# Optimization experiments

Measured on AMD Instinct MI355X. Metric: run time of the kernel, lower is better.

Reference implementation:

```python
"""Hybrid bidirectional encoder trunk (2 layers) applied to two request batches with shared weights.

Per layer (pre-RMSNorm everywhere, Conformer-style macaron):
  x = x + 1/2 * SwiGLU_1(RMSNorm(x))
  u = RMSNorm(x); z = u @ W_in   (one combined projection partitioned among all mixers + branch gates)
    A: short gated conv     y_A = B * conv3(C * x_A)                (512 ch)
    B: multi-scale pooling  y_B = scale * G_g(mean_w(p) - p)          (4 groups x 128, w = 2,4,8,16)
    C: GQA, QK-norm, 2-D axial rotary over the token grid (8 q heads, 2 kv heads, d=64)
    D: differential attention, QK-norm, partial rotary theta=5e5  (4 heads, q/k 2x64, v 128)
    merged = sum_n sigmoid(gate_n(u)) * (y_n @ W_branch_n);  x = x + merged @ W_out
  x = x + 1/2 * SwiGLU_2(RMSNorm(x))
Inputs: x_prompt (BATCH, SEQ, D_MODEL), x_sample (DEC_BATCH, DEC_SEQ, D_MODEL), stacked per-layer weights.
Outputs: (y_prompt (BATCH, SEQ, D_MODEL), y_sample (DEC_BATCH, DEC_SEQ, D_MODEL)).
"""
import math
import jax, jax.numpy as jnp
from jax import lax
import numpy as np

D_MODEL = 1024
BATCH = 4
SEQ = 8192
DEPTH = 2
DEC_BATCH = 16
DEC_SEQ = 2048

GRID_W = 64
HEAD_DIM = 64
D_FF = 2816
N_BRANCH = 4
BRANCH_W = 512
CONV_W = BRANCH_W
POOL_W = BRANCH_W
POOL_WINDOWS = (2, 4, 8, 16)
POOL_GROUP = POOL_W // 4
GQA_HEADS = 8
GQA_KV = 2
GQA_GROUP = GQA_HEADS // GQA_KV
DIFF_HEADS = 4
DIFF_V = 2 * HEAD_DIM
AXIAL_THETA = 10000.0
ROPE_THETA = 500000.0
ROPE_DIM = HEAD_DIM // 4
Q_BLOCK = 128
EPS = 1e-6
IN_SIZES = (CONV_W, CONV_W, CONV_W, POOL_W,
            GQA_HEADS * HEAD_DIM, GQA_KV * HEAD_DIM, GQA_KV * HEAD_DIM,
            DIFF_HEADS * 2 * HEAD_DIM, DIFF_HEADS * 2 * HEAD_DIM, DIFF_HEADS * DIFF_V,
            N_BRANCH * D_MODEL)
IN_W = sum(IN_SIZES)


def rms_norm(x, g):
    xf = x.astype(jnp.float32)
    y = xf * lax.rsqrt(jnp.mean(xf * xf, axis=-1, keepdims=True) + EPS)
    return (y * g.astype(jnp.float32)).astype(x.dtype)


def swiglu(x, g, w_in, w_out):
    h = rms_norm(x, g) @ w_in
    a, b = jnp.split(h, 2, axis=-1)
    return (jax.nn.silu(a) * b) @ w_out


def rope(x, pos, theta):
    n = x.shape[-1]
    half = n // 2
    freqs = jnp.exp(-math.log(theta) * jnp.arange(half, dtype=jnp.float32) * (2.0 / n))
    ang = pos.astype(jnp.float32)[:, None] * freqs[None, :]
    shp = (ang.shape[0],) + (1,) * (x.ndim - 3) + (half,)
    cos = jnp.cos(ang).reshape(shp)
    sin = jnp.sin(ang).reshape(shp)
    xf = x.astype(jnp.float32)
    x1, x2 = xf[..., :half], xf[..., half:]
    return jnp.concatenate([x1 * cos - x2 * sin, x2 * cos + x1 * sin], axis=-1).astype(x.dtype)


def axial_rope(x, row, col):
    half = HEAD_DIM // 2
    return jnp.concatenate([rope(x[..., :half], row, AXIAL_THETA),
                            rope(x[..., half:], col, AXIAL_THETA)], axis=-1)


def partial_rope(x, pos):
    return jnp.concatenate([rope(x[..., :ROPE_DIM], pos, ROPE_THETA), x[..., ROPE_DIM:]], axis=-1)


def short_conv(xin, b_gate, c_gate, w):
    z = c_gate * xin
    zp = jnp.pad(z, ((0, 0), (1, 1), (0, 0)))
    y = w[0] * zp[:, :-2] + w[1] * zp[:, 1:-1] + w[2] * zp[:, 2:]
    return b_gate * y


def pool_mixer(p, w, scale):
    B, S, _ = p.shape
    t = jnp.arange(S)
    pf = p.astype(jnp.float32)
    cs = jnp.concatenate([jnp.zeros((B, 1, POOL_W), jnp.float32), jnp.cumsum(pf, axis=1)], axis=1)
    outs = []
    for gi, win in enumerate(POOL_WINDOWS):
        lo = jnp.clip(t - win // 2, 0, S)
        hi = jnp.clip(t - win // 2 + win, 0, S)
        c = cs[..., gi * POOL_GROUP:(gi + 1) * POOL_GROUP]
        s = jnp.take(c, hi, axis=1) - jnp.take(c, lo, axis=1)
        cnt = (hi - lo).astype(jnp.float32)[:, None]
        outs.append(s / cnt - pf[..., gi * POOL_GROUP:(gi + 1) * POOL_GROUP])
    m = jnp.stack(outs, axis=2).astype(p.dtype)
    y = jnp.einsum('bsgc,gcd->bsgd', m, w).reshape(B, S, POOL_W)
    return y * scale


def gqa_attention(q, k, v, q_norm, k_norm, row, col):
    B, S, _ = q.shape
    q = axial_rope(rms_norm(q.reshape(B, S, GQA_HEADS, HEAD_DIM), q_norm), row, col)
    k = axial_rope(rms_norm(k.reshape(B, S, GQA_KV, HEAD_DIM), k_norm), row, col)
    v = v.reshape(B, S, GQA_KV, HEAD_DIM)
    nb = S // Q_BLOCK
    qb = q.reshape(B, nb, Q_BLOCK, GQA_KV, GQA_GROUP, HEAD_DIM).transpose(1, 0, 2, 3, 4, 5)
    scale = HEAD_DIM ** -0.5

    def block(qi):
        s = jnp.einsum('bqkgd,bskd->bkgqs', qi, k).astype(jnp.float32) * scale
        pr = jax.nn.softmax(s, axis=-1).astype(v.dtype)
        return jnp.einsum('bkgqs,bskd->bqkgd', pr, v)

    o = lax.map(block, qb)
    return o.transpose(1, 0, 2, 3, 4, 5).reshape(B, S, GQA_HEADS * HEAD_DIM)


def diff_attention(q, k, v, q_norm, k_norm, lam_vec, out_norm, lambda_init, pos):
    B, S, _ = q.shape
    q = partial_rope(rms_norm(q.reshape(B, S, DIFF_HEADS, 2, HEAD_DIM), q_norm), pos)
    k = partial_rope(rms_norm(k.reshape(B, S, DIFF_HEADS, 2, HEAD_DIM), k_norm), pos)
    v = v.reshape(B, S, DIFF_HEADS, DIFF_V)
    lv = lam_vec.astype(jnp.float32)
    lam = jnp.exp(jnp.sum(lv[0] * lv[1])) - jnp.exp(jnp.sum(lv[2] * lv[3])) + lambda_init
    nb = S // Q_BLOCK
    qb = q.reshape(B, nb, Q_BLOCK, DIFF_HEADS, 2, HEAD_DIM).transpose(1, 0, 2, 3, 4, 5)
    scale = HEAD_DIM ** -0.5

    def block(qi):
        s = jnp.einsum('bqhcd,bshcd->bhcqs', qi, k).astype(jnp.float32) * scale
        pr = jax.nn.softmax(s, axis=-1)
        a = (pr[:, :, 0] - lam * pr[:, :, 1]).astype(v.dtype)
        return jnp.einsum('bhqs,bshe->bqhe', a, v)

    o = lax.map(block, qb)
    o = o.transpose(1, 0, 2, 3, 4).reshape(B, S, DIFF_HEADS, DIFF_V)
    o = rms_norm(o, out_norm) * (1.0 - lambda_init)
    return o.reshape(B, S, DIFF_HEADS * DIFF_V)


def mixer(h, layer_idx, mix_norm, w_in, b_gate, conv_w, pool_w, pool_scale,
          attn_q_norm, attn_k_norm, diff_q_norm, diff_k_norm, diff_lambda, diff_out_norm,
          w_branch, w_out, row, col, pos):
    B, S, _ = h.shape
    u = rms_norm(h, mix_norm)
    z = u @ w_in
    offs = np.cumsum(IN_SIZES)[:-1].tolist()
    a_x, a_b, a_c, p_in, cq, ck, cv, dq, dk, dv, g = jnp.split(z, offs, axis=-1)
    lambda_init = 0.8 - 0.6 * math.exp(-0.3 * layer_idx)
    branches = (
        short_conv(a_x, a_b, a_c, conv_w),
        pool_mixer(p_in, pool_w, pool_scale),
        gqa_attention(cq, ck, cv, attn_q_norm, attn_k_norm, row, col),
        diff_attention(dq, dk, dv, diff_q_norm, diff_k_norm, diff_lambda, diff_out_norm, lambda_init, pos),
    )
    gates = jax.nn.sigmoid(g + b_gate).reshape(B, S, N_BRANCH, D_MODEL)
    merged = gates[:, :, 0] * (branches[0] @ w_branch[0])
    for n in range(1, N_BRANCH):
        merged = merged + gates[:, :, n] * (branches[n] @ w_branch[n])
    return merged @ w_out


def trunk(x, ffn1_norm, ffn1_w_in, ffn1_w_out, mix_norm, w_in, b_gate, conv_w, pool_w, pool_scale,
          attn_q_norm, attn_k_norm, diff_q_norm, diff_k_norm, diff_lambda, diff_out_norm,
          w_branch, w_out, ffn2_norm, ffn2_w_in, ffn2_w_out):
    S = x.shape[1]
    rows = S // GRID_W
    row = jnp.repeat(jnp.arange(rows), GRID_W)
    col = jnp.tile(jnp.arange(GRID_W), rows)
    pos = jnp.arange(S)
    for i in range(DEPTH):
        x = x + 0.5 * swiglu(x, ffn1_norm[i], ffn1_w_in[i], ffn1_w_out[i])
        x = x + mixer(x, i, mix_norm[i], w_in[i], b_gate[i], conv_w[i], pool_w[i], pool_scale[i],
                      attn_q_norm[i], attn_k_norm[i], diff_q_norm[i], diff_k_norm[i],
                      diff_lambda[i], diff_out_norm[i], w_branch[i], w_out[i], row, col, pos)
        x = x + 0.5 * swiglu(x, ffn2_norm[i], ffn2_w_in[i], ffn2_w_out[i])
    return x


def setup_inputs(seed: int = 0) -> dict:
    key = jax.random.key(seed)
    ks = jax.random.split(key, 24)
    f32 = jnp.float32

    def nrm(k, shape, scale):
        return jax.random.normal(k, shape, f32) * scale

    def gain(k, shape):
        return 1.0 + 0.05 * jax.random.normal(k, shape, f32)

    L, D, F = DEPTH, D_MODEL, D_FF
    return {
        "x_prompt": nrm(ks[0], (BATCH, SEQ, D), 1.0),
        "x_sample": nrm(ks[1], (DEC_BATCH, DEC_SEQ, D), 1.0),
        "ffn1_norm": gain(ks[2], (L, D)),
        "ffn1_w_in": nrm(ks[3], (L, D, 2 * F), D ** -0.5),
        "ffn1_w_out": nrm(ks[4], (L, F, D), F ** -0.5),
        "mix_norm": gain(ks[5], (L, D)),
        "w_in": nrm(ks[6], (L, D, IN_W), D ** -0.5),
        "b_gate": nrm(ks[7], (L, N_BRANCH * D), 0.01),
        "conv_w": nrm(ks[8], (L, 3, CONV_W), 3 ** -0.5),
        "pool_w": nrm(ks[9], (L, 4, POOL_GROUP, POOL_GROUP), POOL_GROUP ** -0.5),
        "pool_scale": 0.5 + 0.05 * jax.random.normal(ks[10], (L, POOL_W), f32),
        "attn_q_norm": gain(ks[11], (L, HEAD_DIM)),
        "attn_k_norm": gain(ks[12], (L, HEAD_DIM)),
        "diff_q_norm": gain(ks[13], (L, HEAD_DIM)),
        "diff_k_norm": gain(ks[14], (L, HEAD_DIM)),
        "diff_lambda": nrm(ks[15], (L, 4, HEAD_DIM), 0.1),
        "diff_out_norm": gain(ks[16], (L, DIFF_V)),
        "w_branch": nrm(ks[17], (L, N_BRANCH, BRANCH_W, D), BRANCH_W ** -0.5),
        "w_out": nrm(ks[18], (L, D, D), D ** -0.5),
        "ffn2_norm": gain(ks[19], (L, D)),
        "ffn2_w_in": nrm(ks[20], (L, D, 2 * F), D ** -0.5),
        "ffn2_w_out": nrm(ks[21], (L, F, D), F ** -0.5),
    }


def reference(x_prompt, x_sample, ffn1_norm, ffn1_w_in, ffn1_w_out, mix_norm, w_in, b_gate,
              conv_w, pool_w, pool_scale, attn_q_norm, attn_k_norm, diff_q_norm, diff_k_norm,
              diff_lambda, diff_out_norm, w_branch, w_out, ffn2_norm, ffn2_w_in, ffn2_w_out):
    y_prompt = trunk(x_prompt, ffn1_norm, ffn1_w_in, ffn1_w_out, mix_norm, w_in, b_gate, conv_w,
                     pool_w, pool_scale, attn_q_norm, attn_k_norm, diff_q_norm, diff_k_norm,
                     diff_lambda, diff_out_norm, w_branch, w_out, ffn2_norm, ffn2_w_in, ffn2_w_out)
    y_sample = trunk(x_sample, ffn1_norm, ffn1_w_in, ffn1_w_out, mix_norm, w_in, b_gate, conv_w,
                     pool_w, pool_scale, attn_q_norm, attn_k_norm, diff_q_norm, diff_k_norm,
                     diff_lambda, diff_out_norm, w_branch, w_out, ffn2_norm, ffn2_w_in, ffn2_w_out)
    return (y_prompt, y_sample)
```

## Files before the change

kernel.hip:

```cpp
#include <hip/hip_runtime.h>
#include <hip/hip_cooperative_groups.h>
#include <cstdio>
namespace cg = cooperative_groups;

typedef unsigned short u16;
using bf16x8 = __attribute__((ext_vector_type(8))) short;
using f32x4  = __attribute__((ext_vector_type(4))) float;
using f32x16 = __attribute__((ext_vector_type(16))) float;
using u32x4  = __attribute__((ext_vector_type(4))) unsigned;
using u32x2  = __attribute__((ext_vector_type(2))) unsigned;
#define DI __device__ __forceinline__

constexpr int TH = 32768;
constexpr int DM = 1024;
constexpr int FF = 2816;
constexpr int NBLK = 256;
constexpr int NTHR = 512;

constexpr long oF1U = 0, oF1D = 5767168, oWCP = 8650752, oWQKV = 10747904, oWG = 13107200,
               oWB = 17301504, oWO = 19398656, oF2U = 20447232, oF2D = 26214400, WLAYER = 29097984;
constexpr long WS_W = 0, WS_XN = 116391936, WS_Y = 183500800, WS_BIG = 317718528, WS_RS = 519045120, WS_BAR = 525336576;
constexpr long BIG_VTG = 150994944, BIG_VTD = BIG_VTG + 8388608;
constexpr long BIG_GS = 67108864, BIG_MS = 100663296;

// ... 122 lines not shown
    tr_job(p.in[4] + (long)l * FF * DM, DM, 0, 0, Wl + oF1D, FF, DM, nullptr);
    tr_job(p.in[6] + (long)l * DM * 8448, 8448, 0, 0, Wl + oWCP, DM, 2048, p.in[5] + l * DM);
    tr_job(p.in[6] + (long)l * DM * 8448, 8448, 2048, 0, Wl + oWQKV, DM, 2304, p.in[5] + l * DM);
    tr_job(p.in[6] + (long)l * DM * 8448, 8448, 4352, 0, Wl + oWG, DM, 4096, p.in[5] + l * DM);
    for (int n = 0; n < 4; ++n) {
      if (n == 1) continue;
      tr_job(p.in[17] + ((long)l * 4 + n) * 512 * DM, DM, 0, 0, Wl + oWB + (long)n * DM * 512, 512, DM, nullptr);
    }
    tr_job(p.in[18] + (long)l * DM * DM, DM, 0, 0, Wl + oWO, DM, DM, nullptr);
    tr_job(p.in[20] + (long)l * DM * 2 * FF, 2 * FF, 0, 1, Wl + oF2U, DM, 2 * FF, p.in[19] + l * DM);
    tr_job(p.in[21] + (long)l * FF * DM, DM, 0, 0, Wl + oF2D, FF, DM, nullptr);
    {
      const float* pw = p.in[9] + (long)l * 4 * 128 * 128;
      const float* sc = p.in[10] + (long)l * 512;
      const float* wb = p.in[17] + ((long)l * 4 + 1) * 512 * DM;
      u16* dst = Wl + oWB + (long)1 * DM * 512;
      for (int idx = blockIdx.x * NTHR + tid_fresh(); idx < 512 * DM; idx += gridDim.x * NTHR) {
        int d = idx & 1023, kk = idx >> 10, g = kk >> 7, c = kk & 127;
        const float* pwr = pw + ((long)g * 128 + c) * 128;
        float acc = 0.f;
        for (int e = 0; e < 128; ++e) acc += pwr[e] * sc[g * 128 + e] * wb[(long)(g * 128 + e) * DM + d];
        dst[(long)d * 512 + kk] = f2bf(acc);
      }
    }
  }
}

DI void xb_phase(const float* __restrict__ x, u16* __restrict__ xb, float* __restrict__ rs_out) {
  const int tidn = tid_fresh(); const int lane = tidn & 63, wid = tidn >> 6;
  for (int row = blockIdx.x * 8 + wid; row < TH; row += gridDim.x * 8) {
    const float* xr = x + (long)row * DM;
    f32x4 v[4];
    float ss = 0.f;
#pragma unroll
    for (int i = 0; i < 4; ++i) { v[i] = *(const f32x4*)(xr + i * 256 + lane * 4);
      const unsigned w0 = pack2(v[i][0], v[i][1]), w1 = pack2(v[i][2], v[i][3]);
      const float a0 = bflo(w0), a1 = bfhi(w0), a2 = bflo(w1), a3 = bfhi(w1);
      ss += a0*a0 + a1*a1 + a2*a2 + a3*a3; }
#pragma unroll
    for (int o = 32; o > 0; o >>= 1) ss += __shfl_xor(ss, o);
    if (lane < 16) rs_out[lane * TH + row] = (lane == 0) ? ss : 0.f;
#pragma unroll
    for (int i = 0; i < 4; ++i) {
      u32x2 w;
      w[0] = pack2(v[i][0], v[i][1]);
      w[1] = pack2(v[i][2], v[i][3]);
      *(u32x2*)(xb + (long)row * DM + i * 256 + lane * 4) = w;
    }
  }
}
DI void rs_prologue(const float* __restrict__ rs16) {
  float* tab = (float*)(smem + 131072);
  const int t = tid_fresh();
  const int pm = (blockIdx.x & 7) * 16 + ((blockIdx.x >> 3) & 7) + 8 * (t >> 8);
  const int row = pm * 256 + (t & 255);
  float s = 0.f;
#pragma unroll
  for (int k = 0; k < 16; ++k) s += rs16[k * TH + row];
  tab[t] = rsqrtf(s * (1.0f / DM) + 1e-6f);
  __syncthreads();
}
DI float rtab_get(int pm, int rl) { return ((const float*)(smem + 131072))[((pm >> 3) & 1) * 256 + rl]; }

#define LAS __attribute__((address_space(3)))
constexpr int BK = 64, HALF = 128, HTB = HALF * BK * 2;

DI int lds_byte(int r, int c) {
  int st = (r >> 4) * 2 + (c >> 5), rr = r & 15, cc = c & 31, ob = rr * 64 + cc * 2;
  return st * 1024 + (ob ^ (((ob >> 9) & 1) << 5));
}
DI void stage_rc(int b, int& R, int& C) {
  int st = b / 1024, sb = b % 1024, swz = sb ^ (((sb >> 9) & 1) << 5);
  R = (st >> 1) * 16 + swz / 64; C = (st & 1) * 32 + (swz % 64) / 2;
}
DI int perm32(int rho) { const int n = rho >> 4, i = rho & 15; return 8 * (i >> 2) + 4 * n + (i & 3); }

struct Unit { int pm, pn, n; long aoff, boff; };
struct Order {
  int nN, nwg, G, c;
  DI bool next(int i, Unit& u) const {
    const int L = i * G + c; if (L >= nwg) return false;
    const int q = nwg >> 3, xcd = L & 7, off = L >> 3, w = xcd * q + off;
    const int nig = 8 * nN, gid = w / nig, rem = w % nig;
    u.pm = gid * 8 + (rem & 7); u.pn = rem >> 3; u.n = 0; u.aoff = 0; u.boff = 0; return true;
  }
};
struct OneUnit { int pm, pn; DI bool next(int i, Unit& u) const { if (i > 0) return false; u.pm = pm; u.pn = pn; u.n = 0; u.aoff = 0; u.boff = 0; return true; } };
struct GateSteps { int pm, pn; DI bool next(int i, Unit& u) const { if (i > 3) return false; u.pm = pm; u.pn = pn; u.n = i; u.aoff = 0; u.boff = (long)i * DM * DM; return true; } };
struct BranchSteps { int pm, pn; DI bool next(int i, Unit& u) const { if (i > 3) return false; u.pm = pm; u.pn = pn; u.n = i; u.aoff = (long)i * 512; u.boff = (long)i * DM * 512; return true; } };

struct Gemm { const u16* A; const u16* Bt; int lda; int K; };

struct EpiSwiglu {
  u16* out; const float* rs;
  DI void operator()(const f32x4 (&acc)[2][2][4][2], const Unit& u, int wr, int wc, int fr, int fq, int tid) const {
    const int row0 = u.pm * 256 + wr * 64 + fr, col0 = u.pn * 128 + wc * 32 + 8 * fq;
#pragma unroll
    for (int ai = 0; ai < 2; ++ai)
#pragma unroll
      for (int m = 0; m < 4; ++m) {
        u16* rowp = out + (size_t)(row0 + ai * HALF + m * 16) * FF + col0;
        const float rr = rtab_get(u.pm, wr * 64 + fr + ai * HALF + m * 16);
        float v[8];
#pragma unroll
        for (int n = 0; n < 2; ++n) {
          f32x4 a = acc[ai][0][m][n] * rr, b = acc[ai][1][m][n] * rr;
#pragma unroll
          for (int j = 0; j < 4; ++j) v[n * 4 + j] = a[j] * __builtin_amdgcn_rcpf(1.0f + __expf(-a[j])) * b[j];
        }
        u32x4 w; w[0] = pack2(v[0], v[1]); w[1] = pack2(v[2], v[3]); w[2] = pack2(v[4], v[5]); w[3] = pack2(v[6], v[7]);
        *(u32x4*)rowp = w;
      }
  }
};
struct EpiResid {
  float* xd; u16* xb; float* rs; float al; int pad_;
  DI void operator()(const f32x4 (&acc)[2][2][4][2], const Unit& u, int wr, int wc, int fr, int fq, int tid) const {
    const int row0 = u.pm * 256 + wr * 64 + fr, col0 = u.pn * 256 + wc * 32 + 8 * fq;
#pragma unroll
    for (int ai = 0; ai < 2; ++ai) {
      u32x4 xv[4][2];
#pragma unroll
      for (int m = 0; m < 4; ++m) {
        const u16* sp = xb + (size_t)(row0 + ai * HALF + m * 16) * DM + col0;
#pragma unroll
        for (int bj = 0; bj < 2; ++bj) xv[m][bj] = *(const u32x4*)(sp + bj * HALF);
      }
#pragma unroll
      for (int m = 0; m < 4; ++m) {
        const size_t ro = (size_t)(row0 + ai * HALF + m * 16) * DM + col0;
        float ss = 0.f;
#pragma unroll
        for (int bj = 0; bj < 2; ++bj) {
          const u32x4 xw = xv[m][bj];
          f32x4 x0 = {bflo(xw[0]), bfhi(xw[0]), bflo(xw[1]), bfhi(xw[1])}, x1 = {bflo(xw[2]), bfhi(xw[2]), bflo(xw[3]), bfhi(xw[3])};
          f32x4 y0 = x0 + al * acc[ai][bj][m][0], y1 = x1 + al * acc[ai][bj][m][1];
          if (xd) { *(f32x4*)(xd + ro + bj * HALF) = y0; *(f32x4*)(xd + ro + bj * HALF + 4) = y1; }
          u32x4 w; w[0] = pack2(y0[0], y0[1]); w[1] = pack2(y0[2], y0[3]); w[2] = pack2(y1[0], y1[1]); w[3] = pack2(y1[2], y1[3]);
          *(u32x4*)(xb + ro + bj * HALF) = w;
          f32x4 r0 = {bflo(w[0]), bfhi(w[0]), bflo(w[1]), bfhi(w[1])}, r1 = {bflo(w[2]), bfhi(w[2]), bflo(w[3]), bfhi(w[3])};
          ss += r0[0]*r0[0] + r0[1]*r0[1] + r0[2]*r0[2] + r0[3]*r0[3] + r1[0]*r1[0] + r1[1]*r1[1] + r1[2]*r1[2] + r1[3]*r1[3];
        }
        ss += __shfl_xor(ss, 16); ss += __shfl_xor(ss, 32);
        if (fq == 0) rs[(u.pn * 4 + wc) * TH + row0 + ai * HALF + m * 16] = ss;
      }
      __builtin_amdgcn_sched_barrier(0);
    }
  }
};
struct EpiStore {
  u16* out; const float* rs; int ldc; int pad_;
  DI void operator()(const f32x4 (&acc)[2][2][4][2], const Unit& u, int wr, int wc, int fr, int fq, int tid) const {
    const int row0 = u.pm * 256 + wr * 64 + fr, col0 = u.pn * 256 + wc * 32 + 8 * fq;
#pragma unroll
    for (int ai = 0; ai < 2; ++ai)
#pragma unroll
      for (int m = 0; m < 4; ++m) {
        u16* rowp = out + (size_t)(row0 + ai * HALF + m * 16) * ldc + col0;
        const float rr = rtab_get(u.pm, wr * 64 + fr + ai * HALF + m * 16);
#pragma unroll
        for (int bj = 0; bj < 2; ++bj) {
          f32x4 v0 = acc[ai][bj][m][0] * rr, v1 = acc[ai][bj][m][1] * rr;
          u32x4 w; w[0] = pack2(v0[0], v0[1]); w[1] = pack2(v0[2], v0[3]); w[2] = pack2(v1[0], v1[1]); w[3] = pack2(v1[2], v1[3]);
          *(u32x4*)(rowp + bj * HALF) = w;
        }
      }
  }
};
struct EpiStore2 {
  u16* out1; u16* out2;
  DI void operator()(const f32x4 (&acc)[2][2][4][2], const Unit& u, int wr, int wc, int fr, int fq, int tid) const {
    const bool first = u.pn < 8;
    u16* out = first ? out1 : out2;
    const int ldc = first ? 2048 : 2304;
    const int row0 = u.pm * 256 + wr * 64 + fr, col0 = (first ? u.pn : u.pn - 8) * 256 + wc * 32 + 8 * fq;
#pragma unroll
    for (int ai = 0; ai < 2; ++ai)
#pragma unroll
      for (int m = 0; m < 4; ++m) {
        u16* rowp = out + (size_t)(row0 + ai * HALF + m * 16) * ldc + col0;
        const float rr = rtab_get(u.pm, wr * 64 + fr + ai * HALF + m * 16);
#pragma unroll
        for (int bj = 0; bj < 2; ++bj) {
          f32x4 v0 = acc[ai][bj][m][0] * rr, v1 = acc[ai][bj][m][1] * rr;
          u32x4 w; w[0] = pack2(v0[0], v0[1]); w[1] = pack2(v0[2], v0[3]); w[2] = pack2(v1[0], v1[1]); w[3] = pack2(v1[2], v1[3]);
          *(u32x4*)(rowp + bj * HALF) = w;
        }
      }
  }
};
struct EpiGate {
  const float* bias; unsigned* gs;
  DI void operator()(const f32x4 (&acc)[2][2][4][2], const Unit& u, int wr, int wc, int fr, int fq, int tid) const {
    const int col0 = u.pn * 256 + wc * 32 + 8 * fq;
    float rr[2][4];
#pragma unroll
    for (int ai = 0; ai < 2; ++ai)
#pragma unroll
      for (int m = 0; m < 4; ++m) rr[ai][m] = rtab_get(u.pm, wr * 64 + fr + ai * HALF + m * 16);
#pragma unroll
    for (int bj = 0; bj < 2; ++bj) {
      f32x4 b0 = *(const f32x4*)(bias + u.n * DM + col0 + bj * HALF), b1 = *(const f32x4*)(bias + u.n * DM + col0 + bj * HALF + 4);
#pragma unroll
      for (int ai = 0; ai < 2; ++ai)
#pragma unroll
        for (int m = 0; m < 4; ++m)
#pragma unroll
          for (int nn = 0; nn < 2; ++nn) {
            const int idx = ((ai * 2 + bj) * 4 + m) * 2 + nn;
            f32x4 v = acc[ai][bj][m][nn] * rr[ai][m] + (nn ? b1 : b0);
            unsigned qv[4];
#pragma unroll
            for (int j = 0; j < 4; ++j) { const float s = __builtin_amdgcn_rcpf(1.0f + __expf(-v[j])); unsigned qq = (unsigned)(s * 255.0f + 0.5f); qv[j] = qq < 1u ? 1u : qq; }
            gs[(u.n * 32 + idx) * NTHR + tid] = qv[0] | (qv[1] << 8) | (qv[2] << 16) | (qv[3] << 24);
          }
    }
  }
};
struct EpiBranchCarry {
  const unsigned* gs; u16* out;
  DI void operator()(f32x4 (&acc)[2][2][4][2], const Unit& u, int wr, int wc, int fr, int fq, int tid) const {
    const int row0 = u.pm * 256 + wr * 64 + fr, col0 = u.pn * 256 + wc * 32 + 8 * fq;
    const int n = u.n;
#pragma unroll
    for (int ai = 0; ai < 2; ++ai) {
      unsigned g0[16], g1[16];
#pragma unroll
      for (int k = 0; k < 16; ++k) {
        g0[k] = gs[(n * 32 + ai * 16 + k) * NTHR + tid];
        g1[k] = (n < 3) ? gs[((n + 1) * 32 + ai * 16 + k) * NTHR + tid] : 0xffffffffu;
      }
#pragma unroll
      for (int bj = 0; bj < 2; ++bj)
#pragma unroll
        for (int m = 0; m < 4; ++m) {
#pragma unroll
          for (int nn = 0; nn < 2; ++nn) {
            const int k = (bj * 4 + m) * 2 + nn;
            const unsigned a0 = g0[k], a1 = g1[k];
            f32x4 a = acc[ai][bj][m][nn];
            a[0] *= (float)(a0 & 255u) * __builtin_amdgcn_rcpf((float)(a1 & 255u)); a[1] *= (float)((a0 >> 8) & 255u) * __builtin_amdgcn_rcpf((float)((a1 >> 8) & 255u));
            a[2] *= (float)((a0 >> 16) & 255u) * __builtin_amdgcn_rcpf((float)((a1 >> 16) & 255u)); a[3] *= (float)(a0 >> 24) * __builtin_amdgcn_rcpf((float)(a1 >> 24));
            acc[ai][bj][m][nn] = a;
          }
          if (n == 3) {
            f32x4 r0 = acc[ai][bj][m][0], r1 = acc[ai][bj][m][1];
            u32x4 w; w[0] = pack2(r0[0], r0[1]); w[1] = pack2(r0[2], r0[3]); w[2] = pack2(r1[0], r1[1]); w[3] = pack2(r1[2], r1[3]);
            *(u32x4*)(out + (size_t)(row0 + ai * HALF + m * 16) * DM + col0 + bj * HALF) = w;
          }
        }
      __builtin_amdgcn_sched_barrier(0);
    }
  }
};

template <bool KEEP = false, class Epi, class Sched>
DI void gemm_phase(const Gemm g, const Sched S, const Epi E) {
  LAS unsigned char* lds = (LAS unsigned char*)smem;
  const int tid = tid_fresh(), wid = __builtin_amdgcn_readfirstlane(tid >> 6), lane = tid & 63, wr = wid >> 2, wc = wid & 3, fr = lane & 15, fq = lane >> 4;
  const int K = g.K, lda = g.lda, nt = K / BK;
  unsigned voffA[2], voffB[2];
#pragma unroll
  for (int i = 0; i < 2; ++i) { int R, C; stage_rc(tid * 16 + i * 8192, R, C); const int Rb = (R & ~31) + perm32(R & 31);
    voffA[i] = (unsigned)(R * lda + C) * 2u; voffB[i] = (unsigned)(Rb * K + C) * 2u; }
  const size_t kstep = (size_t)(BK * 2);
  const size_t hstepA = (size_t)HALF * lda * 2, hstepB = (size_t)HALF * K * 2;
  const size_t tstepA = 2 * hstepA, tstepB = 2 * hstepB;
  const unsigned ldsw = (unsigned)wid * 1024u;
  const int aoff = lds_byte(wr * 64 + fr, fq * 8), boff = lds_byte(wc * 32 + fr, fq * 8);
#define PG8_SA(b, h) (((b) * 2 + (h)) * HTB)
#define PG8_SB(b, h) ((4 + (b) * 2 + (h)) * HTB)
#define PG8_STAGE(bufoff, gbase, voff) do { _Pragma("unroll") for (int _i = 0; _i < 2; ++_i) \
    __builtin_amdgcn_global_load_lds((const unsigned*)((const char*)(gbase) + (voff)[_i]), (LAS unsigned*)(lds + (bufoff) + ldsw + _i * 8192), 16, 0, 0); } while (0)
#define PG8_LDA(dst, b, h) do { _Pragma("unroll") for (int m = 0; m < 4; ++m) _Pragma("unroll") for (int k = 0; k < 2; ++k) dst[m][k] = *(const LAS bf16x8*)(lds + PG8_SA(b, h) + aoff + m * 2048 + k * 1024); } while (0)
#define PG8_LDB(dst, b, h) do { _Pragma("unroll") for (int n = 0; n < 2; ++n) _Pragma("unroll") for (int k = 0; k < 2; ++k) dst[n][k] = *(const LAS bf16x8*)(lds + PG8_SB(b, h) + boff + n * 2048 + k * 1024); } while (0)
#define PG8_MMA(ai, bj, At, Bt) do { __builtin_amdgcn_s_setprio(1); _Pragma("unroll") for (int m = 0; m < 4; ++m) _Pragma("unroll") for (int n = 0; n < 2; ++n) _Pragma("unroll") for (int k = 0; k < 2; ++k) \
    acc[ai][bj][m][n] = __builtin_amdgcn_mfma_f32_16x16x32_bf16(Bt[n][k], At[m][k], acc[ai][bj][m][n], 0, 0, 0); __builtin_amdgcn_s_setprio(0); } while (0)
#define PG8_WAIT_V(n) asm volatile("s_waitcnt vmcnt(" #n ")" ::: "memory")
#define PG8_WAIT_L(n) asm volatile("s_waitcnt lgkmcnt(" #n ")" ::: "memory")
#define PG8_BAR __builtin_amdgcn_s_barrier()
#define PG8_SCHED __builtin_amdgcn_sched_barrier(0)
  Unit cur, nxt; int ui = 0;
  if (!S.next(0, cur)) return;
  f32x4 acc[2][2][4][2];
#pragma unroll
  for (int a = 0; a < 2; ++a)
#pragma unroll
    for (int b = 0; b < 2; ++b)
#pragma unroll
      for (int m = 0; m < 4; ++m)
#pragma unroll
        for (int n = 0; n < 2; ++n) acc[a][b][m][n] = (f32x4){0.f, 0.f, 0.f, 0.f};
  bf16x8 At[4][2], B0[2][2], B1[2][2];
  const char* cA = (const char*)g.A + cur.aoff * 2 + (size_t)cur.pm * tstepA; const char* cB = (const char*)g.Bt + cur.boff * 2 + (size_t)cur.pn * tstepB;
  PG8_STAGE(PG8_SB(0, 0), cB, voffB); PG8_STAGE(PG8_SA(0, 0), cA, voffA); PG8_STAGE(PG8_SB(0, 1), cB + hstepB, voffB); PG8_STAGE(PG8_SA(0, 1), cA + hstepA, voffA);
  if (wr == 1) PG8_BAR;
  PG8_WAIT_V(4); PG8_BAR;
  PG8_STAGE(PG8_SB(1, 0), cB + kstep, voffB); PG8_STAGE(PG8_SA(1, 0), cA + kstep, voffA); PG8_STAGE(PG8_SB(1, 1), cB + hstepB + kstep, voffB);
  PG8_WAIT_V(6); PG8_BAR;
  for (;;) {
    const bool has_next = S.next(ui + 1, nxt);
    const char* nA = has_next ? (const char*)g.A + nxt.aoff * 2 + (size_t)nxt.pm * tstepA : cA; const char* nB = has_next ? (const char*)g.Bt + nxt.boff * 2 + (size_t)nxt.pn * tstepB : cB;
    for (int t = 0; t < nt; t += 2) {
      const bool last = (t == nt - 2);
      const char* a1 = cA + (size_t)(t + 1) * kstep;
      const char* a2 = last ? nA : cA + (size_t)(t + 2) * kstep; const char* b2 = last ? nB : cB + (size_t)(t + 2) * kstep;
      const char* a3 = a2 + kstep; const char* b3 = b2 + kstep;
      PG8_LDB(B0, 0, 0); PG8_SCHED; PG8_LDA(At, 0, 0); PG8_STAGE(PG8_SA(1, 1), a1 + hstepA, voffA);
      PG8_WAIT_L(8); PG8_BAR; PG8_WAIT_L(0); PG8_MMA(0, 0, At, B0); PG8_BAR; PG8_SCHED;
      PG8_LDB(B1, 0, 1); PG8_STAGE(PG8_SB(0, 0), b2, voffB);
      PG8_BAR; PG8_WAIT_L(0); PG8_MMA(0, 1, At, B1); PG8_BAR;
      PG8_LDA(At, 0, 1); PG8_STAGE(PG8_SA(0, 0), a2, voffA);
      PG8_BAR; PG8_WAIT_L(0); PG8_MMA(1, 0, At, B0); PG8_BAR; PG8_SCHED;
      PG8_STAGE(PG8_SB(0, 1), b2 + hstepB, voffB);
      PG8_WAIT_V(6); PG8_BAR; PG8_MMA(1, 1, At, B1); PG8_BAR;
      PG8_LDB(B0, 1, 0); PG8_SCHED; PG8_LDA(At, 1, 0); PG8_STAGE(PG8_SA(0, 1), a2 + hstepA, voffA);
      PG8_WAIT_L(8); PG8_BAR; PG8_WAIT_L(0); PG8_MMA(0, 0, At, B0); PG8_BAR; PG8_SCHED;
      PG8_LDB(B1, 1, 1); PG8_STAGE(PG8_SB(1, 0), b3, voffB);
      PG8_BAR; PG8_WAIT_L(0); PG8_MMA(0, 1, At, B1); PG8_BAR;
      PG8_LDA(At, 1, 1); PG8_STAGE(PG8_SA(1, 0), a3, voffA);
      PG8_BAR; PG8_WAIT_L(0); PG8_MMA(1, 0, At, B0); PG8_BAR; PG8_SCHED;
      PG8_STAGE(PG8_SB(1, 1), b3 + hstepB, voffB);
      PG8_WAIT_V(6); PG8_BAR; PG8_MMA(1, 1, At, B1); PG8_BAR;
    }
    E(acc, cur, wr, wc, fr, fq, wid * 64 + lane);
    if (!has_next) break;
    if (!KEEP)
#pragma unroll
// ... 318 lines not shown
        f32x16 sc0 = MFMA32(kf[0], qf[0][0], nsv);
#pragma unroll
        for (int t = 1; t < 4; ++t) sc0 = MFMA32(kf[t], qf[0][t], sc0);
        f32x16 sc1 = MFMA32(kf[0], qf[NQ - 1][0], nsv);
#pragma unroll
        for (int t = 1; t < 4; ++t) sc1 = MFMA32(kf[t], qf[NQ - 1][t], sc1);
        __builtin_amdgcn_s_setprio(0);
        SB_;
        bf16x8 pf0[2], pf1[2];
        SOFTMAX_PACK(sc0, ls0, pf0);
        SB_;
        __builtin_amdgcn_s_setprio(1);
#pragma unroll
        for (int k2 = 0; k2 < 2; ++k2)
#pragma unroll
          for (int d = 0; d < NDV; ++d) o[0][d] = MFMA32(vf[k2][d], pf0[k2], o[0][d]);
        __builtin_amdgcn_s_setprio(0);
        SB_;
        SOFTMAX_PACK(sc1, ls1, pf1);
        SB_;
        __builtin_amdgcn_s_setprio(1);
#pragma unroll
        for (int k2 = 0; k2 < 2; ++k2)
#pragma unroll
          for (int d = 0; d < NDV; ++d) o[NQ - 1][d] = MFMA32(vf[k2][d], pf1[k2], o[NQ - 1][d]);
        __builtin_amdgcn_s_setprio(0);
        SB_;
      }
    }
#undef SB_
#undef SOFTMAX_PACK
    if (kt + 1 < nkt) LSTORE(st ^ 1);
    __syncthreads();
  }
#undef GLOAD
#undef LSTORE
  const float l0 = ls0 + __shfl_xor(ls0, 32);
  const float i0 = 1.0f / l0;
  if (!DIFF) {
    const float l1 = ls1 + __shfl_xor(ls1, 32);
    const float i1 = 1.0f / l1;
#pragma unroll
    for (int hh = 0; hh < NQ; ++hh)
#pragma unroll
      for (int d = 0; d < NDV; ++d)
#pragma unroll
        for (int g = 0; g < 4; ++g) {
          const float iv = hh ? i1 : i0;
          u32x2 w;
          w[0] = pack2(o[hh][d][4*g] * iv, o[hh][d][4*g+1] * iv);
          w[1] = pack2(o[hh][d][4*g+2] * iv, o[hh][d][4*g+3] * iv);
          *(u32x2*)(Y + (long)q * 2048 + ycol + hh * 64 + d * 32 + 8 * g + 4 * h) = w;
        }
  } else {
    float* exch = (float*)smem + (wid & 3) * 4096 + lane;
    if (csub == 1) {
#pragma unroll
      for (int d = 0; d < NDV; ++d)
#pragma unroll
        for (int i = 0; i < 16; ++i) exch[(d * 16 + i) * 64] = o[0][d][i] * i0;
    }
    __syncthreads();
    if (csub == 0) {
      float ss = 0.f;
#pragma unroll
      for (int d = 0; d < NDV; ++d)
#pragma unroll
        for (int i = 0; i < 16; ++i) { float v = o[0][d][i] * i0 - lam * exch[(d * 16 + i) * 64]; o[0][d][i] = v; ss += v * v; }
      ss += __shfl_xor(ss, 32);
      const float rn = rsqrtf(ss * (1.0f / 128.0f) + 1e-6f) * oscale;
#pragma unroll
      for (int d = 0; d < NDV; ++d)
#pragma unroll
        for (int g = 0; g < 4; ++g) {
          const int dv = d * 32 + 8 * g + 4 * h;
          f32x4 gn = *(const f32x4*)(onorm + dv);
          u32x2 w;
          w[0] = pack2(o[0][d][4*g] * rn * gn[0], o[0][d][4*g+1] * rn * gn[1]);
          w[1] = pack2(o[0][d][4*g+2] * rn * gn[2], o[0][d][4*g+3] * rn * gn[3]);
          *(u32x2*)(Y + (long)q * 2048 + ycol + dv) = w;
        }
    }
    __syncthreads();
  }
}

DI float wave_max_abs64(const float* g) {
  float v = fabsf(g[tid_fresh() & 63]);
#pragma unroll
  for (int o = 32; o > 0; o >>= 1) v = fmaxf(v, __shfl_xor(v, o));
  return v;
}

DI void attn_phase(const Params& p, int l, int S, const u16* zq, const u16* VTg, const u16* VTd, u16* Y) {
  const float L2E = 1.4426950408889634f;
  const float* gq = p.in[11] + l * 64; const float* gk = p.in[12] + l * 64;
  const float* dgq = p.in[13] + l * 64; const float* dgk = p.in[14] + l * 64;
  const float shift_g = -8.0f * 1.02f * wave_max_abs64(gq) * wave_max_abs64(gk) * L2E;
  const float shift_d = -8.0f * 1.02f * wave_max_abs64(dgq) * wave_max_abs64(dgk) * L2E;
  const float* lv = p.in[15] + l * 256;
  const int ln_ = tid_fresh() & 63;
  float a = lv[ln_] * lv[64 + ln_], b = lv[128 + ln_] * lv[192 + ln_];
#pragma unroll
  for (int o = 32; o > 0; o >>= 1) { a += __shfl_xor(a, o); b += __shfl_xor(b, o); }
  const float lam_init = (l == 0) ? 0.2f : 0.3555090675909693f;
  const float lam = expf(a) - expf(b) + lam_init;
  const float* onorm = p.in[16] + l * 128;
  const int b_ = blockIdx.x, x = b_ & 7, bi = b_ >> 3;
  {
    const int nqb = S / 128;
    for (int rr = 0; rr < 4; ++rr) {
      const int lin = rr * 256 + x * 32 + bi;
      const int combo = lin / nqb, qb = lin % nqb, seq = combo >> 2, hd = combo & 3;
      attn_item<1>(zq, VTd, Y, S, seq * S, (seq * 4 + hd) * 128, 768 + hd * 128, 768 + hd * 128 + 64,
                   1280 + hd * 128, 1280 + hd * 128 + 64, 1536 + hd * 128, qb, shift_d, lam, onorm, 1.0f - lam_init);
    }
  }
  {
    const int nqb = S / 256;
    for (int rr = 0; rr < 2; ++rr) {
      const int lin = rr * 256 + x * 32 + bi;
      const int combo = lin / nqb, qb = lin % nqb, seq = combo >> 2, hd = combo & 3;
      const int kvh = hd >> 1;
      attn_item<0>(zq, VTg, Y, S, seq * S, (seq * 2 + kvh) * 64, hd * 128, hd * 128 + 64,
                   512 + kvh * 64, 512 + kvh * 64, 1024 + hd * 128, qb, shift_g, 0.f, onorm, 1.0f);
    }
  }
}

DI void branch_phase(const u16* XN, const u16* Y, const u16* WG, const u16* WB, const float* bgate,
                     u16* merged, u16* gs_all, float* ms_all, const float* rs) {
  unsigned* gs = (unsigned*)(ms_all + (long)blockIdx.x * 65536);
  Order o = make_order(4);
  for (int i = 0;; ++i) {
    Unit u; if (!o.next(i, u)) break;
    {
      Gemm g1; g1.A = XN; g1.lda = DM; g1.Bt = WG; g1.K = DM;
      GateSteps gsch; gsch.pm = u.pm; gsch.pn = u.pn;
      EpiGate e1; e1.bias = bgate; e1.gs = gs;
      gemm_phase(g1, gsch, e1);
    }
    Gemm g2; g2.A = Y; g2.lda = 2048; g2.Bt = WB; g2.K = 512;
    BranchSteps bs; bs.pm = u.pm; bs.pn = u.pn;
    EpiBranchCarry e2; e2.gs = gs; e2.out = merged;
    gemm_phase<true>(g2, bs, e2);
  }
}

__global__ void __launch_bounds__(NTHR) mega(Params p) {
  cg::grid_group grid = cg::this_grid();
  volatile XLAS unsigned* xst = (volatile XLAS unsigned*)(smem + 147456);
  if (threadIdx.x == 0) { xst[0] = 0u; xst[1] = 0u; xst[2] = 0u; xst[3] = 0u; }
  __syncthreads();
  XcdBarrier xbar = xcd_barrier_post((unsigned*)(p.ws + WS_BAR), xst);
  prep_weights(p);
  grid.sync();

  u16* W = (u16*)(p.ws + WS_W);
  u16* XN = (u16*)(p.ws + WS_XN);
  u16* Y = (u16*)(p.ws + WS_Y);
  char* BIG = p.ws + WS_BIG;
  float* RSa = (float*)(p.ws + WS_RS);
  float* RSb = RSa + 16 * TH;
  float* RSc = RSb + 16 * TH;
  for (int hf = 0; hf < 2; ++hf) {
    const int S = hf == 0 ? 8192 : 2048;
    const float* xin = p.in[hf];
    float* xo = p.out + (long)hf * TH * DM;
    xb_phase(xin, XN, RSc);
    xcd_barrier(xbar);
    for (int l = 0; l < 2; ++l) {
      const u16* Wl = W + (long)l * WLAYER;
      rs_prologue(RSc);
      { Gemm g; g.A = XN; g.lda = DM; g.Bt = Wl + oF1U; g.K = DM; EpiSwiglu e; e.out = (u16*)BIG; e.rs = RSc; gemm_phase(g, make_order(22), e); }
      xcd_barrier(xbar);
      { Gemm g; g.A = (u16*)BIG; g.lda = FF; g.Bt = Wl + oF1D; g.K = FF; EpiResid e; e.xd = nullptr; e.al = 0.5f; e.xb = XN; e.rs = RSa; e.pad_ = 0; gemm_phase(g, make_order(4), e); }
      xcd_barrier(xbar);
      rs_prologue(RSa);
      { Gemm g; g.A = XN; g.lda = DM; g.Bt = Wl + oWCP; g.K = DM; EpiStore2 e; e.out1 = (u16*)xo; e.out2 = (u16*)BIG; gemm_phase(g, make_order(17), e); }
      xcd_barrier(xbar);
      convpool_phase((const u16*)xo, Y, p.in[8] + l * 1536, S);
      qkprep_phase((u16*)BIG, (u16*)(BIG + BIG_VTG), (u16*)(BIG + BIG_VTD), S,
                   p.in[11] + l * 64, p.in[12] + l * 64, p.in[13] + l * 64, p.in[14] + l * 64);
      xcd_barrier(xbar);
      attn_phase(p, l, S, (const u16*)BIG, (const u16*)(BIG + BIG_VTG), (const u16*)(BIG + BIG_VTD), Y);
      xcd_barrier(xbar);
      rs_prologue(RSa);
      branch_phase(XN, Y, Wl + oWG, Wl + oWB, p.in[7] + l * 4096, (u16*)BIG, (u16*)(BIG + BIG_GS), (float*)(BIG + BIG_MS), RSa);
      xcd_barrier(xbar);
      { Gemm g; g.A = (u16*)BIG; g.lda = DM; g.Bt = Wl + oWO; g.K = DM; EpiResid e; e.xd = nullptr; e.al = 1.0f; e.xb = XN; e.rs = RSb; e.pad_ = 0; gemm_phase(g, make_order(4), e); }
      xcd_barrier(xbar);
      rs_prologue(RSb);
      { Gemm g; g.A = XN; g.lda = DM; g.Bt = Wl + oF2U; g.K = DM; EpiSwiglu e; e.out = (u16*)BIG; e.rs = RSb; gemm_phase(g, make_order(22), e); }
      xcd_barrier(xbar);
      { Gemm g; g.A = (u16*)BIG; g.lda = FF; g.Bt = Wl + oF2D; g.K = FF; EpiResid e; e.xd = (l == 1) ? xo : nullptr; e.al = 0.5f; e.xb = XN; e.rs = RSc; e.pad_ = 0; gemm_phase(g, make_order(4), e); }
      xcd_barrier(xbar);
    }
  }
}

extern "C" void kernel_launch(void* const* d_in, const int* in_sizes, int n_in, void* d_out, int out_size,
                              void* d_ws, size_t ws_size, hipStream_t stream) {
  constexpr size_t kLds = 147456 + 16;
  static int inited = 0;
  if (!inited) {
    (void)hipFuncSetAttribute((const void*)mega, hipFuncAttributeMaxDynamicSharedMemorySize, (int)kLds);
    inited = 1;
  }
  Params p{};
  for (int i = 0; i < 22; ++i) p.in[i] = (const float*)d_in[i];
  p.out = (float*)d_out; p.ws = (char*)d_ws;
  (void)hipMemsetAsync((char*)d_ws + WS_BAR, 0, 16384, stream);
  void* args[] = {&p};
  hipError_t e = hipLaunchCooperativeKernel((void*)mega, dim3(NBLK), dim3(NTHR), args, kLds, stream);
  if (e != hipSuccess) fprintf(stderr, "cooperative launch failed: %s\n", hipGetErrorString(e));
}
```

Baseline: 12.20 ms.

## Split conv/pool and QKV projections into separate GEMM phases, zero barrier in-kernel

Replaces the single combined projection GEMM (which wrote conv/pool outputs into the output buffer and QKV into BIG) with two GEMM phases. The first writes conv/pool to BIG and feeds the conv/pool phase; the second writes QKV to BIG before QK prep. It also drops the host-side memset of the barrier words and instead zeros them from block 0 before grid.sync. The likely aim is to remove the scratch use of the output buffer and the extra memset launch, at the cost of two added grid-wide barriers and a second GEMM launch-phase with less parallel work per phase.

```diff
diff --git a/kernel.hip b/kernel.hip
--- a/kernel.hip
+++ b/kernel.hip
@@ -298,28 +298,6 @@
   u16* out; const float* rs; int ldc; int pad_;
   DI void operator()(const f32x4 (&acc)[2][2][4][2], const Unit& u, int wr, int wc, int fr, int fq, int tid) const {
     const int row0 = u.pm * 256 + wr * 64 + fr, col0 = u.pn * 256 + wc * 32 + 8 * fq;
-#pragma unroll
-    for (int ai = 0; ai < 2; ++ai)
-#pragma unroll
-      for (int m = 0; m < 4; ++m) {
-        u16* rowp = out + (size_t)(row0 + ai * HALF + m * 16) * ldc + col0;
-        const float rr = rtab_get(u.pm, wr * 64 + fr + ai * HALF + m * 16);
-#pragma unroll
-        for (int bj = 0; bj < 2; ++bj) {
-          f32x4 v0 = acc[ai][bj][m][0] * rr, v1 = acc[ai][bj][m][1] * rr;
-          u32x4 w; w[0] = pack2(v0[0], v0[1]); w[1] = pack2(v0[2], v0[3]); w[2] = pack2(v1[0], v1[1]); w[3] = pack2(v1[2], v1[3]);
-          *(u32x4*)(rowp + bj * HALF) = w;
-        }
-      }
-  }
-};
-struct EpiStore2 {
-  u16* out1; u16* out2;
-  DI void operator()(const f32x4 (&acc)[2][2][4][2], const Unit& u, int wr, int wc, int fr, int fq, int tid) const {
-    const bool first = u.pn < 8;
-    u16* out = first ? out1 : out2;
-    const int ldc = first ? 2048 : 2304;
-    const int row0 = u.pm * 256 + wr * 64 + fr, col0 = (first ? u.pn : u.pn - 8) * 256 + wc * 32 + 8 * fq;
 #pragma unroll
     for (int ai = 0; ai < 2; ++ai)
 #pragma unroll
@@ -944,9 +922,10 @@
   volatile XLAS unsigned* xst = (volatile XLAS unsigned*)(smem + 147456);
   if (threadIdx.x == 0) { xst[0] = 0u; xst[1] = 0u; xst[2] = 0u; xst[3] = 0u; }
   __syncthreads();
-  XcdBarrier xbar = xcd_barrier_post((unsigned*)(p.ws + WS_BAR), xst);
+  if (blockIdx.x == 0) { unsigned* bw = (unsigned*)(p.ws + WS_BAR); for (int i = threadIdx.x; i < XCD_BAR_WORDS; i += NTHR) bw[i] = 0u; }
   prep_weights(p);
   grid.sync();
+  XcdBarrier xbar = xcd_barrier_post((unsigned*)(p.ws + WS_BAR), xst);
 
   u16* W = (u16*)(p.ws + WS_W);
   u16* XN = (u16*)(p.ws + WS_XN);
@@ -969,9 +948,13 @@
       { Gemm g; g.A = (u16*)BIG; g.lda = FF; g.Bt = Wl + oF1D; g.K = FF; EpiResid e; e.xd = nullptr; e.al = 0.5f; e.xb = XN; e.rs = RSa; e.pad_ = 0; gemm_phase(g, make_order(4), e); }
       xcd_barrier(xbar);
       rs_prologue(RSa);
-      { Gemm g; g.A = XN; g.lda = DM; g.Bt = Wl + oWCP; g.K = DM; EpiStore2 e; e.out1 = (u16*)xo; e.out2 = (u16*)BIG; gemm_phase(g, make_order(17), e); }
-      xcd_barrier(xbar);
-      convpool_phase((const u16*)xo, Y, p.in[8] + l * 1536, S);
+      { Gemm g; g.A = XN; g.lda = DM; g.Bt = Wl + oWCP; g.K = DM; EpiStore e; e.out = (u16*)BIG; e.ldc = 2048; e.rs = RSa; gemm_phase(g, make_order(8), e); }
+      xcd_barrier(xbar);
+      convpool_phase((const u16*)BIG, Y, p.in[8] + l * 1536, S);
+      xcd_barrier(xbar);
+      rs_prologue(RSa);
+      { Gemm g; g.A = XN; g.lda = DM; g.Bt = Wl + oWQKV; g.K = DM; EpiStore e; e.out = (u16*)BIG; e.ldc = 2304; e.rs = RSa; gemm_phase(g, make_order(9), e); }
+      xcd_barrier(xbar);
       qkprep_phase((u16*)BIG, (u16*)(BIG + BIG_VTG), (u16*)(BIG + BIG_VTD), S,
                    p.in[11] + l * 64, p.in[12] + l * 64, p.in[13] + l * 64, p.in[14] + l * 64);
       xcd_barrier(xbar);
@@ -1002,7 +985,6 @@
   Params p{};
   for (int i = 0; i < 22; ++i) p.in[i] = (const float*)d_in[i];
   p.out = (float*)d_out; p.ws = (char*)d_ws;
-  (void)hipMemsetAsync((char*)d_ws + WS_BAR, 0, 16384, stream);
   void* args[] = {&p};
   hipError_t e = hipLaunchCooperativeKernel((void*)mega, dim3(NBLK), dim3(NTHR), args, kLds, stream);
   if (e != hipSuccess) fprintf(stderr, "cooperative launch failed: %s\n", hipGetErrorString(e));
```

New measurement: 12.14 ms. Within noise of the previous version (-0.5%).
